# Optimization experiments

Hardware: AMD Instinct MI355X
Metric: run time of the kernel (lower is better)

The kernel has to match this reference:

```python
import jax, jax.numpy as jnp
from jax import lax

D_MODEL = 2048
BATCH = 2
SEQ = 4096
DEC_BATCH = 8
DEC_SEQ = 1
PAST_LEN = 16384

HEAD_DIM = 64
D_RWKV = D_MODEL // 2
D_ATT = D_MODEL - D_RWKV
D_MIX = D_RWKV + D_ATT
N_RWKV_HEADS = D_RWKV // HEAD_DIM
N_ATT_HEADS = D_ATT // HEAD_DIM
LORA_W = 96
LORA_A = 96
SHIFT_W = 3 * D_RWKV + LORA_W + LORA_A
D_IN = SHIFT_W + D_RWKV + 4 * D_ATT
DIL_PATTERNS = ((128, 1), (512, 4), (2048, 16))
WIN_MAX = max(w for w, _ in DIL_PATTERNS)
BLK = 128
RMS_EPS = 1e-6
GN_EPS = 64e-5
L2_EPS = 1e-12


def rms_norm(x, g, eps=RMS_EPS):
    x32 = x.astype(jnp.float32)
    return x32 * lax.rsqrt(jnp.mean(x32 * x32, axis=-1, keepdims=True) + eps) * g.astype(jnp.float32)


def alibi_slopes(n_heads):
    return 2.0 ** (-8.0 * jnp.arange(1, n_heads + 1, dtype=jnp.float32) / n_heads)


def wkv7_scan(S0, r, decay, k, v, a_vec, b_vec):
    def step(S, inp):
        r_t, w_t, k_t, v_t, a_t, b_t = inp
        sa = jnp.einsum('bhij,bhj->bhi', S, a_t)
        S = S * w_t[:, :, None, :] + sa[..., None] * b_t[:, :, None, :] + v_t[..., None] * k_t[:, :, None, :]
        y_t = jnp.einsum('bhij,bhj->bhi', S, r_t)
        return S, y_t
    xs = tuple(jnp.swapaxes(t, 0, 1) for t in (r, decay, k, v, a_vec, b_vec))
    S_T, ys = lax.scan(step, S0, xs)
    return S_T, jnp.swapaxes(ys, 0, 1)


def rwkv7_branch(zs_mix, g_r, S0, w0, w_up, a0, a_up, k_k, k_a, r_k, gn_w, gn_b):
    B, T, _ = zs_mix.shape
    heads = lambda t: t.reshape(B, T, N_RWKV_HEADS, HEAD_DIM)
    r = zs_mix[..., 0:D_RWKV]
    k = zs_mix[..., D_RWKV:2 * D_RWKV]
    v = zs_mix[..., 2 * D_RWKV:3 * D_RWKV]
    wd = zs_mix[..., 3 * D_RWKV:3 * D_RWKV + LORA_W]
    ad = zs_mix[..., 3 * D_RWKV + LORA_W:SHIFT_W]
    w_raw = w0 + jnp.tanh(wd) @ w_up.astype(jnp.float32)
    decay = jnp.exp(-jnp.exp(-jax.nn.softplus(-w_raw) - 0.5))
    a = jax.nn.sigmoid(a0 + ad @ a_up.astype(jnp.float32))
    kk = heads(k * k_k)
    kk = kk / jnp.maximum(jnp.sqrt(jnp.sum(kk * kk, axis=-1, keepdims=True)), L2_EPS)
    k = k * (1.0 + (a - 1.0) * k_a)
    rh, kh, vh, ah = heads(r), heads(k), heads(v), heads(a)
    S_T, y = wkv7_scan(S0, rh, heads(decay), kh, vh, -kk, kk * ah)
    mean = jnp.mean(y, axis=-1, keepdims=True)
    var = jnp.mean(jnp.square(y - mean), axis=-1, keepdims=True)
    y = ((y - mean) * lax.rsqrt(var + GN_EPS)).reshape(B, T, D_RWKV) * gn_w + gn_b
    y = y + (jnp.sum(rh * kh * r_k, axis=-1, keepdims=True) * vh).reshape(B, T, D_RWKV)
    return y * jax.nn.silu(g_r), S_T


def dilated_band_attention(q, k, v, slopes, window, dil):
    B, T, H, D = q.shape
    n_back = window // dil
    L = -(-T // dil)
    nb = -(-L // BLK)
    pad = nb * BLK * dil - T
    blockify = lambda t: jnp.pad(t, ((0, 0), (0, pad), (0, 0), (0, 0))).reshape(B, nb, BLK, dil, H, D)
    with_prev = lambda t: jnp.concatenate(
        [jnp.pad(t, ((0, 0), (1, 0), (0, 0), (0, 0), (0, 0), (0, 0)))[:, :-1], t], axis=2)
    qb = blockify(q)
    kc = with_prev(blockify(k))
    vc = with_prev(blockify(v))
    qi = jnp.arange(BLK)[:, None]
    kj = jnp.arange(2 * BLK)[None, :]
    off = BLK + qi - kj
    valid = ((off >= 0) & (off <= n_back))[None] & ((jnp.arange(nb)[:, None, None] > 0) | (kj[None] >= BLK))
    bias = -slopes[:, None, None] * (off * dil).astype(jnp.float32)[None]
    s = jnp.einsum('bnqrhd,bnkrhd->bnrhqk', qb, kc) + bias[None, None, None]
    s = jnp.where(valid[None, :, None, None], s, -jnp.inf)
    lse = jax.nn.logsumexp(s, axis=-1)
    p = jnp.exp(s - lse[..., None])
    o = jnp.einsum('bnrhqk,bnkrhd->bnqrhd', p, vc).reshape(B, nb * BLK * dil, H, D)[:, :T]
    lse = jnp.transpose(lse, (0, 1, 4, 2, 3)).reshape(B, nb * BLK * dil, H)[:, :T]
    return o, lse


def dilated_gather_attention(q, k_ext, v_ext, slopes, window, dil, buf):
    S = q.shape[1]
    n_keys = window // dil + 1
    offs = jnp.arange(n_keys) * dil
    idx = buf + jnp.arange(S)[:, None] - offs[None, :]
    valid = idx >= 0
    idx = jnp.maximum(idx, 0)
    kg = k_ext[:, idx]
    vg = v_ext[:, idx]
    s = jnp.einsum('bshd,bsjhd->bshj', q, kg) - slopes[None, None, :, None] * offs.astype(jnp.float32)[None, None, None, :]
    s = jnp.where(valid[None, :, None, :], s, -jnp.inf)
    lse = jax.nn.logsumexp(s, axis=-1)
    p = jnp.exp(s - lse[..., None])
    return jnp.einsum('bshj,bsjhd->bshd', p, vg), lse


def mixer_layer(x, shift_prev, S0, k_past, v_past, norm_w, w_in, mu_shift, w0, w_up, a0, a_up,
                k_k, k_a, r_k, gn_w, gn_b, q_norm, k_norm, w_out):
    B, T, _ = x.shape
    xn = rms_norm(x, norm_w).astype(w_in.dtype)
    z = jnp.einsum('btd,de->bte', xn, w_in).astype(jnp.float32)
    zs = z[..., :SHIFT_W]
    zs_prev = jnp.concatenate([shift_prev.astype(jnp.float32)[:, None], zs[:, :-1]], axis=1)
    zs_mix = zs + mu_shift.astype(jnp.float32) * (zs_prev - zs)
    o0 = SHIFT_W
    g_r = z[..., o0:o0 + D_RWKV]
    o0 += D_RWKV
    q = z[..., o0:o0 + D_ATT].reshape(B, T, N_ATT_HEADS, HEAD_DIM)
    ka = z[..., o0 + D_ATT:o0 + 2 * D_ATT].reshape(B, T, N_ATT_HEADS, HEAD_DIM)
    va = z[..., o0 + 2 * D_ATT:o0 + 3 * D_ATT].reshape(B, T, N_ATT_HEADS, HEAD_DIM)
    g_a = z[..., o0 + 3 * D_ATT:o0 + 4 * D_ATT]

    y_r, S_T = rwkv7_branch(zs_mix, g_r, S0, w0, w_up, a0, a_up, k_k, k_a, r_k, gn_w, gn_b)

    qn = rms_norm(q, q_norm) * (HEAD_DIM ** -0.5)
    kn = rms_norm(ka, k_norm)
    slopes = alibi_slopes(N_ATT_HEADS)
    if k_past is None:
        outs = [dilated_band_attention(qn, kn, va, slopes, w, d) for w, d in DIL_PATTERNS]
        keep = min(WIN_MAX, T)
        k_rows, v_rows = kn[:, T - keep:], va[:, T - keep:]
    else:
        buf = k_past.shape[1]
        k_ext = jnp.concatenate([k_past.astype(jnp.float32), kn], axis=1)
        v_ext = jnp.concatenate([v_past.astype(jnp.float32), va], axis=1)
        outs = [dilated_gather_attention(qn, k_ext, v_ext, slopes, w, d, buf) for w, d in DIL_PATTERNS]
        k_rows, v_rows = kn, va
    o_stack = jnp.stack([o for o, _ in outs])
    lse_stack = jnp.stack([l for _, l in outs])
    mix_w = jax.nn.softmax(lse_stack, axis=0)
    o_att = jnp.sum(mix_w[..., None] * o_stack, axis=0).reshape(B, T, D_ATT) * jax.nn.silu(g_a)

    mix = jnp.concatenate([y_r, o_att], axis=-1).astype(w_out.dtype)
    y = x + jnp.einsum('bte,ed->btd', mix, w_out).astype(x.dtype)
    return y, S_T, zs[:, -1], k_rows, v_rows


def setup_inputs(seed: int = 0) -> dict:
    key = jax.random.key(seed)
    ks = jax.random.split(key, 24)
    f32 = jnp.float32
    buf = min(WIN_MAX, PAST_LEN)
    nrm = lambda k, shape, s: s * jax.random.normal(k, shape, f32)
    return {
        'x_prompt': nrm(ks[0], (BATCH, SEQ, D_MODEL), 1.0),
        'x_sample': nrm(ks[1], (DEC_BATCH, DEC_SEQ, D_MODEL), 1.0),
        'state_wkv': nrm(ks[2], (DEC_BATCH, N_RWKV_HEADS, HEAD_DIM, HEAD_DIM), 0.3),
        'state_shift': nrm(ks[3], (DEC_BATCH, SHIFT_W), 1.0),
        'cache_k_win': nrm(ks[4], (DEC_BATCH, buf, N_ATT_HEADS, HEAD_DIM), 1.0),
        'cache_v_win': nrm(ks[5], (DEC_BATCH, buf, N_ATT_HEADS, HEAD_DIM), 1.0),
        'norm_w': 1.0 + nrm(ks[6], (D_MODEL,), 0.05),
        'w_in': nrm(ks[7], (D_MODEL, D_IN), D_MODEL ** -0.5),
        'mu_shift': jax.random.uniform(ks[8], (SHIFT_W,), f32, 0.0, 1.0),
        'w0': jax.random.uniform(ks[9], (D_RWKV,), f32, -2.5, 0.5),
        'w_up': nrm(ks[10], (LORA_W, D_RWKV), 0.5 * LORA_W ** -0.5),
        'a0': nrm(ks[11], (D_RWKV,), 0.5),
        'a_up': nrm(ks[12], (LORA_A, D_RWKV), 0.5 * LORA_A ** -0.5),
        'k_k': 0.85 + nrm(ks[13], (D_RWKV,), 0.05),
        'k_a': 1.0 + nrm(ks[14], (D_RWKV,), 0.05),
        'r_k': nrm(ks[15], (N_RWKV_HEADS, HEAD_DIM), 0.1),
        'gn_w': 1.0 + nrm(ks[16], (D_RWKV,), 0.05),
        'gn_b': nrm(ks[17], (D_RWKV,), 0.05),
        'q_norm': 1.0 + nrm(ks[18], (HEAD_DIM,), 0.05),
        'k_norm': 1.0 + nrm(ks[19], (HEAD_DIM,), 0.05),
        'w_out': nrm(ks[20], (D_MIX, D_MODEL), D_MIX ** -0.5),
    }


def reference(x_prompt, x_sample, state_wkv, state_shift, cache_k_win, cache_v_win,
              norm_w, w_in, mu_shift, w0, w_up, a0, a_up, k_k, k_a, r_k, gn_w, gn_b,
              q_norm, k_norm, w_out):
    weights = (norm_w, w_in, mu_shift, w0, w_up, a0, a_up, k_k, k_a, r_k, gn_w, gn_b, q_norm, k_norm, w_out)
    B = x_prompt.shape[0]
    shift0 = jnp.zeros((B, SHIFT_W), jnp.float32)
    S0 = jnp.zeros((B, N_RWKV_HEADS, HEAD_DIM, HEAD_DIM), jnp.float32)
    y_prompt, wkv_p, shift_p, k_p, v_p = mixer_layer(x_prompt, shift0, S0, None, None, *weights)
    y_sample, wkv_s, shift_s, k_s, v_s = mixer_layer(
        x_sample, state_shift, state_wkv.astype(jnp.float32), cache_k_win, cache_v_win, *weights)
    return (y_prompt, y_sample,
            wkv_p.astype(state_wkv.dtype), shift_p.astype(state_shift.dtype),
            k_p.astype(cache_k_win.dtype), v_p.astype(cache_v_win.dtype),
            wkv_s.astype(state_wkv.dtype), shift_s.astype(state_shift.dtype),
            k_s.astype(cache_k_win.dtype), v_s.astype(cache_v_win.dtype))
```

## Files before the change

### kernel.hip

```cpp
#define PROBE_DUP 0
#include <hip/hip_runtime.h>
#include <hip/hip_cooperative_groups.h>
#include <cstdio>
#include <cstdint>
namespace cg = cooperative_groups;
namespace pg8 {
#define PG8_LAS __attribute__((address_space(3)))
typedef unsigned short bf16_t;
typedef short bf16x8 __attribute__((ext_vector_type(8)));
typedef float f32x4 __attribute__((ext_vector_type(4)));
typedef unsigned u32x4 __attribute__((ext_vector_type(4)));
constexpr int BM = 256, BK = 64, HALF = 128, HTB = HALF * BK * 2, STAGE_BYTES = 8 * HTB, NXCD = 8, WGM = 8;
__host__ __device__ __forceinline__ int lds_byte(int r, int c) { const int st = (r >> 4) * 2 + (c >> 5), rr = r & 15, cc = c & 31, ob = rr * 64 + cc * 2; return st * 1024 + (ob ^ (((ob >> 9) & 1) << 5)); }
__host__ __device__ __forceinline__ void stage_rc(int b, int& R, int& C) { const int st = b / 1024, sb = b % 1024, swz = sb ^ (((sb >> 9) & 1) << 5); R = (st >> 1) * 16 + swz / 64; C = (st & 1) * 32 + (swz % 64) / 2; }
__host__ __device__ __forceinline__ int perm32(int rho) { const int n = rho >> 4, i = rho & 15; return 8 * (i >> 2) + 4 * n + (i & 3); }

struct Unit { int pm, pn; };
struct Gemm { const bf16_t* A; const bf16_t* Bt; int M, N, K; };

struct StaticOrder {
    int nM, nN, nwg, G, c;
    __host__ __device__ void init(int M, int N, int G_, int c_) { nM = M / BM; nN = N / BM; nwg = nM * nN; G = G_; c = c_; }
    __host__ __device__ bool next(int i, Unit& u) const {
        const long L = (long)i * G + c; if (L >= nwg) return false;
// ... 195 lines not shown
            for (int ai = 0; ai < 2; ++ai)
#pragma unroll
                for (int m = 0; m < 4; ++m) { const int row = rowb + ai * 128 + m * 16;
#pragma unroll
                    for (int bj = 0; bj < 2; ++bj) { const int col = sec * 1024 + lcb + bj * 32; const f32x4 v0 = acc[ai][bj][m][0], v1 = acc[ai][bj][m][1];
                        u32x4 w; w.x = pk2(v0[0], v0[1]); w.y = pk2(v0[2], v0[3]); w.z = pk2(v1[0], v1[1]); w.w = pk2(v1[2], v1[3]);
                        *(u32x4*)(zs + (size_t)row * SHW + col) = w;
                        shift_out(row, col, v0, v1); } }
        } else if (sec == 3 || sec == 7) {
            const int cb = (sec == 7 ? 1024 : 0) + lcb;
#pragma unroll
            for (int ai = 0; ai < 2; ++ai)
#pragma unroll
                for (int m = 0; m < 4; ++m) { const int row = rowb + ai * 128 + m * 16;
#pragma unroll
                    for (int bj = 0; bj < 2; ++bj) { const f32x4 v0 = acc[ai][bj][m][0], v1 = acc[ai][bj][m][1];
                        u32x4 w; w.x = pk2(silu_f(v0[0]), silu_f(v0[1])); w.y = pk2(silu_f(v0[2]), silu_f(v0[3])); w.z = pk2(silu_f(v1[0]), silu_f(v1[1])); w.w = pk2(silu_f(v1[2]), silu_f(v1[3]));
                        *(u32x4*)(mixg + (size_t)row * 2048 + cb + bj * 32) = w; } }
        } else if (sec == 6) {
#pragma unroll
            for (int ai = 0; ai < 2; ++ai)
#pragma unroll
                for (int m = 0; m < 4; ++m) { const int row = rowb + ai * 128 + m * 16;
                    float* dst = nullptr; const int t = row & (TSEQ - 1);
                    if (row < MP) { if (t >= 2048) dst = out + O_VP + ((size_t)((row >> 12) * 2048 + (t - 2048))) * 1024; }
                    else if (row < MTOT) dst = out + O_VS + (size_t)(row - MP) * 1024;
#pragma unroll
                    for (int bj = 0; bj < 2; ++bj) { const int col = lcb + bj * 32; const f32x4 v0 = acc[ai][bj][m][0], v1 = acc[ai][bj][m][1];
                        u32x4 w; w.x = pk2(v0[0], v0[1]); w.y = pk2(v0[2], v0[3]); w.z = pk2(v1[0], v1[1]); w.w = pk2(v1[2], v1[3]);
                        *(u32x4*)(va + (size_t)row * 1024 + col) = w;
                        if (dst) { *(f32x4*)(dst + col) = v0; *(f32x4*)(dst + col + 4) = v1; } } }
        } else {
            const bool isq = (sec == 4);
            const float* nwp = isq ? qnw : knw; const float sc = isq ? 0.125f : 1.0f;
            f32x4 nw[2][2];
#pragma unroll
            for (int bj = 0; bj < 2; ++bj) { nw[bj][0] = *(const f32x4*)(nwp + bj * 32 + fq * 8); nw[bj][1] = *(const f32x4*)(nwp + bj * 32 + fq * 8 + 4); }
            bf16_t* ob = isq ? qn : kn;
#pragma unroll
            for (int ai = 0; ai < 2; ++ai)
#pragma unroll
                for (int m = 0; m < 4; ++m) { const int row = rowb + ai * 128 + m * 16;
                    float ss = 0.f;
#pragma unroll
                    for (int bj = 0; bj < 2; ++bj)
#pragma unroll
                        for (int n = 0; n < 2; ++n) { const f32x4 x = acc[ai][bj][m][n]; ss += (x[0] * x[0] + x[1] * x[1]) + (x[2] * x[2] + x[3] * x[3]); }
                    ss += __shfl_xor(ss, 16); ss += __shfl_xor(ss, 32);
                    const float rs = rsqrtf(ss * (1.f / 64.f) + 1e-6f) * sc;
                    float* dst = nullptr; const int t = row & (TSEQ - 1);
                    if (!isq) { if (row < MP) { if (t >= 2048) dst = out + O_KP + ((size_t)((row >> 12) * 2048 + (t - 2048))) * 1024; }
                                else if (row < MTOT) dst = out + O_KS + (size_t)(row - MP) * 1024; }
#pragma unroll
                    for (int bj = 0; bj < 2; ++bj) { const int col = lcb + bj * 32; const f32x4 v0 = acc[ai][bj][m][0] * rs * nw[bj][0], v1 = acc[ai][bj][m][1] * rs * nw[bj][1];
                        u32x4 w; w.x = pk2(v0[0], v0[1]); w.y = pk2(v0[2], v0[3]); w.z = pk2(v1[0], v1[1]); w.w = pk2(v1[2], v1[3]);
                        *(u32x4*)(ob + (size_t)row * 1024 + col) = w;
                        if (dst) { *(f32x4*)(dst + col) = v0; *(f32x4*)(dst + col + 4) = v1; } } }
        }
    }
};
struct EpiOut {
    static constexpr bool PERM = true, AFTER_DRAIN = false;
    const float *xp, *xs; float* out;
    __device__ __forceinline__ void operator()(const f32x4 (&acc)[2][2][4][2], const pg8::Unit& u, int wr, int wc, int fr, int fq) const {
        const int rowb = u.pm * 256 + wr * 64 + fr, colb = u.pn * 256 + wc * 32 + fq * 8;
#pragma unroll
        for (int ai = 0; ai < 2; ++ai)
#pragma unroll
            for (int m = 0; m < 4; ++m) { const int row = rowb + ai * 128 + m * 16;
                const float* xr; float* orow;
                if (row < MP) { xr = xp + (size_t)row * DM; orow = out + O_Y + (size_t)row * DM; }
                else if (row < MTOT) { xr = xs + (size_t)(row - MP) * DM; orow = out + O_YS + (size_t)(row - MP) * DM; }
                else continue;
#pragma unroll
                for (int bj = 0; bj < 2; ++bj) { const int col = colb + bj * 128;
                    *(f32x4*)(orow + col) = acc[ai][bj][m][0] + *(const f32x4*)(xr + col);
                    *(f32x4*)(orow + col + 4) = acc[ai][bj][m][1] + *(const f32x4*)(xr + col + 4); } }
    }
};

__device__ __forceinline__ void p0_transpose_item(const float* W, int Nsrc, int src_n0, int k0, bf16_t* WT, int dst_row0, int Kdst, LAS float* scr, int lane) {
    if (src_n0 < 0) {
        const int c = lane & 7;
#pragma unroll
        for (int j = 0; j < 4; ++j) { const int n = (lane >> 3) + 8 * j; *(u32x4*)(WT + (size_t)(dst_row0 + n) * Kdst + k0 + 8 * c) = (u32x4){0u, 0u, 0u, 0u}; }
        return;
    }
#pragma unroll 8
    for (int i = 0; i < 32; ++i) { const int kk = 2 * i + (lane >> 5); scr[kk * 33 + (lane & 31)] = W[(size_t)(k0 + kk) * Nsrc + src_n0 + (lane & 31)]; }
    LDS_WAIT(); asm volatile("" ::: "memory");
    const int c = lane & 7;
#pragma unroll
    for (int j = 0; j < 4; ++j) { const int n = (lane >> 3) + 8 * j; const LAS float* s = scr + (8 * c) * 33 + n;
        u32x4 o; o.x = pk2(s[0 * 33], s[1 * 33]); o.y = pk2(s[2 * 33], s[3 * 33]); o.z = pk2(s[4 * 33], s[5 * 33]); o.w = pk2(s[6 * 33], s[7 * 33]);
        *(u32x4*)(WT + (size_t)(dst_row0 + n) * Kdst + k0 + 8 * c) = o; }
    LDS_WAIT(); asm volatile("" ::: "memory");
}
__device__ __forceinline__ int win_src_col(int n0) {
    const int T = n0 >> 8, p = n0 & 255;
    if (T < 32) { const int s = T >> 2, ts = T & 3, bj = p >> 7, wc = (p & 127) >> 5; const int lc = ts * 256 + wc * 64 + bj * 32;
        return (s < 3 ? s * 1024 : SHW + (s - 3) * 1024) + lc; }
    return p < 192 ? 3072 + p : -1;
}
__device__ __forceinline__ void p0_prologue(const float* xp, const float* xs, const float* nwp, const float* w_in, const float* w_up, const float* a_up, const float* w_out, unsigned char* ws, LAS unsigned char* lds, int G, int bx, int wave, int lane, int tid) {
    LAS float* scr = (LAS float*)(lds + wave * 16384);
    const int gw = bx * NW + wave, NGW = G * NW;
    bf16_t* winT = (bf16_t*)(ws + WS_WIN); bf16_t* woutT = (bf16_t*)(ws + WS_WOUT);
    constexpr int I_IN = 32 * (NPAD / 32), I_OUT = 32 * (DM / 32);
    for (int it = gw; it < I_IN + I_OUT; it += NGW) {
        if (it < I_IN) { const int kb = it / (NPAD / 32), nb = it % (NPAD / 32); p0_transpose_item(w_in, 8384, win_src_col(nb * 32), kb * 64, winT, nb * 32, DM, scr, lane); }
        else { const int r = it - I_IN; const int kb = r / (DM / 32), nb = r % (DM / 32); p0_transpose_item(w_out, DM, nb * 32, kb * 64, woutT, nb * 32, DM, scr, lane); }
    }
    { bf16_t* wupT = (bf16_t*)(ws + WS_WUP); bf16_t* aupT = (bf16_t*)(ws + WS_AUP);
      for (int i = bx * NT + tid; i < 2 * 1024 * 12; i += G * NT) { const int which = i / 12288, r = i % 12288, n = r / 12, c = r % 12;
          const float* W = which ? a_up : w_up; bf16_t* D = which ? aupT : wupT;
          u32x4 o; o.x = pk2(W[(8 * c + 0) * 1024 + n], W[(8 * c + 1) * 1024 + n]); o.y = pk2(W[(8 * c + 2) * 1024 + n], W[(8 * c + 3) * 1024 + n]);
          o.z = pk2(W[(8 * c + 4) * 1024 + n], W[(8 * c + 5) * 1024 + n]); o.w = pk2(W[(8 * c + 6) * 1024 + n], W[(8 * c + 7) * 1024 + n]);
          *(u32x4*)(D + n * 96 + 8 * c) = o; } }
    bf16_t* xn = (bf16_t*)(ws + WS_XN);
    for (int m = gw; m < MPAD; m += NGW) {
        u32x2* o8 = (u32x2*)(xn + (size_t)m * DM) + lane;
        if (m >= MTOT) {
#pragma unroll
            for (int j = 0; j < 8; ++j) o8[64 * j] = (u32x2){0u, 0u};
            continue; }
        const float* xrow = m < MP ? xp + (size_t)m * DM : xs + (size_t)(m - MP) * DM;
        const f32x4* xr = (const f32x4*)xrow + lane;
        f32x4 v[8]; float s = 0.f;
#pragma unroll
        for (int j = 0; j < 8; ++j) { v[j] = xr[64 * j]; s += (v[j].x * v[j].x + v[j].y * v[j].y) + (v[j].z * v[j].z + v[j].w * v[j].w); }
        const float rstd = rsqrtf(wave_sum(s) * (1.f / DM) + 1e-6f);
#pragma unroll
        for (int j = 0; j < 8; ++j) { const f32x4 g = ((const f32x4*)nwp)[lane + 64 * j]; const f32x4 y = v[j] * rstd * g;
            o8[64 * j] = (u32x2){pk2(y.x, y.y), pk2(y.z, y.w)}; }
    }
}
__device__ __forceinline__ size_t e_rec(int m, int h) { return m < MP ? ((size_t)((m >> 12) * 16 + h) * TSEQ + (m & (TSEQ - 1))) : ((size_t)32 * TSEQ + (size_t)(m - MP) * 16 + h); }
struct F8 { f32x4 a, b; };
__device__ __forceinline__ F8 ld_bf8(const bf16_t* p) { const u32x4 w = *(const u32x4*)p; F8 r; r.a = (f32x4){bflo(w.x), bfhi(w.x), bflo(w.y), bfhi(w.y)}; r.b = (f32x4){bflo(w.z), bfhi(w.z), bflo(w.w), bfhi(w.w)}; return r; }
__device__ __forceinline__ F8 ld_prev8(const bf16_t* zs, const float* sst, int m, int col) {
    F8 r;
    if (m >= MP) { const float* p = sst + (m - MP) * SHW + col; r.a = *(const f32x4*)p; r.b = *(const f32x4*)(p + 4); return r; }
    if ((m & (TSEQ - 1)) == 0) { r.a = (f32x4){0.f, 0.f, 0.f, 0.f}; r.b = r.a; return r; }
    return ld_bf8(zs + (size_t)(m - 1) * SHW + col);
}
__device__ __forceinline__ float ld_prev1(const bf16_t* zs, const float* sst, int m, int col) {
    if (m >= MP) return sst[(m - MP) * SHW + col];
    if ((m & (TSEQ - 1)) == 0) return 0.f;
    return bf2f(zs[(size_t)(m - 1) * SHW + col]);
}
__device__ __forceinline__ float tanh_f(float x) { return 1.f - 2.f / (1.f + __expf(2.f * x)); }
__device__ __forceinline__ bf16x8 pack_bf8(f32x4 a, f32x4 b) { u32x4 w; w.x = pk2(a[0], a[1]); w.y = pk2(a[2], a[3]); w.z = pk2(b[0], b[1]); w.w = pk2(b[2], b[3]); return __builtin_bit_cast(bf16x8, w); }

__device__ __forceinline__ void prep_unit(int tg, const bf16_t* zs, unsigned char* Eb, const bf16_t* wupT, const bf16_t* aupT, const float* sst, const float* mu,
                                          const float* w0, const float* a0, const float* k_k, const float* k_a, int wave, int lane) {
    const int q = lane & 15, g = lane >> 4;
    const bool samp = (tg >= 512);
    const int mA = samp ? MP + (q < 8 ? q : 7) : 16 * tg + q;
    bf16x8 Aw[3], Aa[3];
#pragma unroll
    for (int ks = 0; ks < 3; ++ks) {
        { const int col = 3072 + 32 * ks + 8 * g; const F8 c = ld_bf8(zs + (size_t)mA * SHW + col), p = ld_prev8(zs, sst, mA, col);
          const f32x4 m0 = *(const f32x4*)(mu + col), m1 = *(const f32x4*)(mu + col + 4);
          f32x4 xa = c.a + m0 * (p.a - c.a), xb = c.b + m1 * (p.b - c.b);
#pragma unroll
          for (int i = 0; i < 4; ++i) { xa[i] = tanh_f(xa[i]); xb[i] = tanh_f(xb[i]); }
          Aw[ks] = pack_bf8(xa, xb); }
        { const int col = 3168 + 32 * ks + 8 * g; const F8 c = ld_bf8(zs + (size_t)mA * SHW + col), p = ld_prev8(zs, sst, mA, col);
          const f32x4 m0 = *(const f32x4*)(mu + col), m1 = *(const f32x4*)(mu + col + 4);
          const f32x4 xa = c.a + m0 * (p.a - c.a), xb = c.b + m1 * (p.b - c.b);
          Aa[ks] = pack_bf8(xa, xb); }
    }
#pragma unroll 1
    for (int hh = 0; hh < 2; ++hh) {
        const int h = 2 * wave + hh;
        float kkr[4][4], av[4][4]; float ss[4] = {0.f, 0.f, 0.f, 0.f};
#pragma unroll
        for (int j = 0; j < 4; ++j) {
            const int ch = h * 64 + 16 * j + q;
            f32x4 cw = (f32x4){0.f, 0.f, 0.f, 0.f}, ca = cw;
#pragma unroll
            for (int ks = 0; ks < 3; ++ks) {
                const bf16x8 bw = *(const bf16x8*)(wupT + ch * 96 + 32 * ks + 8 * g), ba = *(const bf16x8*)(aupT + ch * 96 + 32 * ks + 8 * g);
                cw = __builtin_amdgcn_mfma_f32_16x16x32_bf16(Aw[ks], bw, cw, 0, 0, 0);
                ca = __builtin_amdgcn_mfma_f32_16x16x32_bf16(Aa[ks], ba, ca, 0, 0, 0);
            }
            const float w0c = w0[ch], a0c = a0[ch], kkc = k_k[ch], kac = k_a[ch], mur = mu[ch], muk = mu[1024 + ch], muv = mu[2048 + ch];
#pragma unroll
            for (int c = 0; c < 4; ++c) {
                const int tk = 4 * g + c; const int m = samp ? MP + (tk < 8 ? tk : 7) : 16 * tg + tk;
                const float a = sigmoid_f(a0c + ca[c]);
                const float ev = -expm1f(-0.60653065971f * sigmoid_f(w0c + cw[c]));
                const float rc = bf2f(zs[(size_t)m * SHW + ch]), kc = bf2f(zs[(size_t)m * SHW + 1024 + ch]), vc = bf2f(zs[(size_t)m * SHW + 2048 + ch]);
                const float rp = ld_prev1(zs, sst, m, ch), kp = ld_prev1(zs, sst, m, 1024 + ch), vp = ld_prev1(zs, sst, m, 2048 + ch);
                const float rv = rc + mur * (rp - rc), vv = vc + muv * (vp - vc);
                const float km = kc + muk * (kp - kc);
                const float kr = km * kkc; kkr[j][c] = kr; ss[c] += kr * kr; av[j][c] = a;
                if (!(samp && tk >= 8)) { h16* e = (h16*)(Eb + e_rec(m, h) * ESTRIDE) + 16 * j + q;
                    e[0] = (h16)ev; e[64] = (h16)(km * (1.f + (a - 1.f) * kac)); e[256] = (h16)rv; e[320] = (h16)vv; }
            }
            asm volatile("" ::: "memory");
        }
#pragma unroll
        for (int c = 0; c < 4; ++c) { float s = ss[c]; s += __shfl_xor(s, 1); s += __shfl_xor(s, 2); s += __shfl_xor(s, 4); s += __shfl_xor(s, 8); ss[c] = 1.f / fmaxf(sqrtf(s), 1e-12f); }
#pragma unroll
        for (int c = 0; c < 4; ++c) {
            const int tk = 4 * g + c; if (samp && tk >= 8) continue;
            const int m = samp ? MP + tk : 16 * tg + tk;
            h16* e = (h16*)(Eb + e_rec(m, h) * ESTRIDE);
#pragma unroll
            for (int j = 0; j < 4; ++j) { const int cl = 16 * j + q; const float kk = kkr[j][c] * ss[c];
                e[128 + cl] = (h16)(-kk); e[192 + cl] = (h16)(kk * av[j][c]); }
        }
    }
}

__device__ __forceinline__ s16x4 tr_read(LAS unsigned char* p) { return __builtin_bit_cast(s16x4, __builtin_amdgcn_ds_read_tr16_b64_v4i16((LAS s16x4*)p)); }
constexpr int ACC_PITCH = 68;
__device__ __forceinline__ void attn_unit(int unit, const bf16_t* qn, const bf16_t* kn, const bf16_t* va, const bf16_t* mixg, bf16_t* mixo, LAS unsigned char* lds, int wave, int lane, int tid) {
    const int b = unit >> 8, h = (unit >> 4) & 15, sp = unit & 15;
    const int mb = b * TSEQ, tb = sp * 256;
    LAS float* accL = (LAS float*)lds; LAS float* mL = (LAS float*)(lds + 256 * ACC_PITCH * 4); LAS float* lL = mL + 256;
    LAS unsigned char* vst = lds + 256 * ACC_PITCH * 4 + 2048 + wave * 2304;
    const int q = lane & 15, g = lane >> 4;
    const float slope = exp2f(-0.5f * (float)(h + 1));
#pragma unroll 1
    for (int p = 0; p < 3; ++p) {
        const int d = p == 0 ? 1 : (p == 1 ? 4 : 16);
        const float sd = slope * (float)d;
#pragma unroll 1
        for (int tt = 0; tt < 2; ++tt) {
            const int tile = 2 * wave + tt;
            const int base = p == 0 ? 16 * tile : (p == 1 ? 64 * (tile >> 2) + (tile & 3) : tile);
            const int tok0 = tb + base;
            const bf16_t* qp = qn + (size_t)(mb + tok0 + q * d) * 1024 + h * 64 + 8 * g;
            const bf16x8 qa = *(const bf16x8*)qp, qb = *(const bf16x8*)(qp + 32);
            float m_run = -INFINITY, l_run = 0.f;
            f32x4 O[4];
#pragma unroll
            for (int i = 0; i < 4; ++i) O[i] = (f32x4){0.f, 0.f, 0.f, 0.f};
#pragma unroll 1
            for (int ks = 0; ks < 9; ++ks) {
                int kt = tok0 + (16 * ks + q - 128) * d; kt = kt < 0 ? 0 : kt;
                const bf16_t* kp = kn + (size_t)(mb + kt) * 1024 + h * 64 + 8 * g;
                const bf16x8 ka = *(const bf16x8*)kp, kb = *(const bf16x8*)(kp + 32);
                int vt = tok0 + (16 * ks + (lane >> 2) - 128) * d; vt = vt < 0 ? 0 : vt;
                const bf16_t* vp = va + (size_t)(mb + vt) * 1024 + h * 64 + 16 * (lane & 3);
                const u32x4 v0 = *(const u32x4*)vp, v1 = *(const u32x4*)(vp + 8);
                asm volatile("" ::: "memory");
                *(LAS u32x4*)(vst + (lane >> 2) * 144 + (lane & 3) * 32) = v0; *(LAS u32x4*)(vst + (lane >> 2) * 144 + (lane & 3) * 32 + 16) = v1;
                f32x4 S = (f32x4){0.f, 0.f, 0.f, 0.f};
                S = __builtin_amdgcn_mfma_f32_16x16x32_bf16(ka, qa, S, 0, 0, 0);
                S = __builtin_amdgcn_mfma_f32_16x16x32_bf16(kb, qb, S, 0, 0, 0);
                float s[4]; float mx = -INFINITY;
#pragma unroll
                for (int c = 0; c < 4; ++c) { const int ki = 16 * ks + 4 * g + c; const int off = q + 128 - ki; const int ktok = tok0 + (ki - 128) * d;
                    const bool valid = (off >= 0) && (off <= 128) && (ktok >= 0);
                    s[c] = valid ? S[c] - sd * (float)off : -INFINITY; mx = fmaxf(mx, s[c]); }
                mx = fmaxf(mx, __shfl_xor(mx, 16)); mx = fmaxf(mx, __shfl_xor(mx, 32));
                const float m_new = fmaxf(m_run, mx);
                float sc = 1.f, pe[4] = {0.f, 0.f, 0.f, 0.f};
                if (m_new > -INFINITY) { sc = __expf(m_run - m_new);
#pragma unroll
                    for (int c = 0; c < 4; ++c) pe[c] = __expf(s[c] - m_new); }
                l_run = l_run * sc + ((pe[0] + pe[1]) + (pe[2] + pe[3])); m_run = m_new;
#pragma unroll
                for (int i = 0; i < 4; ++i) O[i] = O[i] * sc;
                u32x2 pw; pw.x = pk2(pe[0], pe[1]); pw.y = pk2(pe[2], pe[3]);
                const s16x4 pb = __builtin_bit_cast(s16x4, pw);
                LDS_WAIT(); asm volatile("" ::: "memory");
#pragma unroll
                for (int blk = 0; blk < 4; ++blk) {
                    const s16x4 vtr = tr_read(vst + (4 * g + ((lane & 15) >> 2)) * 144 + (16 * blk + 4 * (lane & 3)) * 2);
                    O[blk] = __builtin_amdgcn_mfma_f32_16x16x16bf16_1k(vtr, pb, O[blk], 0, 0, 0);
                }
                LDS_WAIT(); asm volatile("" ::: "memory");
            }
            l_run += __shfl_xor(l_run, 16); l_run += __shfl_xor(l_run, 32);
            const int ti = base + q * d;
            LAS float* ar = accL + ti * ACC_PITCH + 4 * g;
            if (p == 0) {
#pragma unroll
                for (int blk = 0; blk < 4; ++blk) *(LAS f32x4*)(ar + 16 * blk) = O[blk];
                if (g == 0) { mL[ti] = m_run; lL[ti] = l_run; }
            } else {
                const float mo = mL[ti], lo = lL[ti];
                const float mn = fmaxf(mo, m_run), ao = __expf(mo - mn), an = __expf(m_run - mn);
#pragma unroll
                for (int blk = 0; blk < 4; ++blk) { const f32x4 old = *(LAS f32x4*)(ar + 16 * blk); *(LAS f32x4*)(ar + 16 * blk) = old * ao + O[blk] * an; }
                LDS_WAIT(); asm volatile("" ::: "memory");
                if (g == 0) { mL[ti] = mn; lL[ti] = lo * ao + l_run * an; }
            }
        }
        __syncthreads();
    }
    {
        const int ti = tid >> 1, hf = tid & 1;
        const float inv = 1.f / lL[ti];
        const size_t go = (size_t)(mb + tb + ti) * 2048 + 1024 + h * 64 + 32 * hf; const bf16_t* gp = mixg + go; bf16_t* op = mixo + go;
        const LAS float* ar = accL + ti * ACC_PITCH + 32 * hf;
#pragma unroll
        for (int c8 = 0; c8 < 4; ++c8) { const F8 gt = ld_bf8(gp + 8 * c8); const f32x4 o0 = *(const LAS f32x4*)(ar + 8 * c8) * inv * gt.a, o1 = *(const LAS f32x4*)(ar + 8 * c8 + 4) * inv * gt.b;
            u32x4 w; w.x = pk2(o0[0], o0[1]); w.y = pk2(o0[2], o0[3]); w.z = pk2(o1[0], o1[1]); w.w = pk2(o1[2], o1[3]);
            *(u32x4*)(op + 8 * c8) = w; }
    }
    __syncthreads();
}

constexpr int SA_KC = 26, SA_NKC = 5, SA_NPART = 15, SA_TASKS = 128 * SA_NPART, SA_PSTRIDE = 66;
__device__ __forceinline__ void attn_sample_part(int task, const bf16_t* qn, const bf16_t* kn, const bf16_t* va, const float* ck, const float* cv, float* part, int lane) {
    const int sbh = task / SA_NPART, pk = task % SA_NPART, p = pk / SA_NKC, kc = pk % SA_NKC;
    const int sb = sbh >> 4, h = sbh & 15, m = MP + sb; const int d = p == 0 ? 1 : (p == 1 ? 4 : 16);
    const float ql = bf2f(qn[(size_t)m * 1024 + h * 64 + lane]);
    const float slope = exp2f(-0.5f * (float)(h + 1));
    float kv[SA_KC];
#pragma unroll
    for (int jj = 0; jj < SA_KC; ++jj) { const int j = SA_KC * kc + jj; const int jc = j > 128 ? 128 : j;
        kv[jj] = (jc == 0) ? bf2f(kn[(size_t)m * 1024 + h * 64 + lane]) : ck[(((size_t)sb * 2048 + (2048 - jc * d)) * 16 + h) * 64 + lane]; }
    float sc[SA_KC]; float mx = -INFINITY;
#pragma unroll
    for (int jj = 0; jj < SA_KC; ++jj) { const int j = SA_KC * kc + jj; const float dot = wave_sum(ql * kv[jj]);
        sc[jj] = (j <= 128) ? dot - slope * (float)(j * d) : -INFINITY; mx = fmaxf(mx, sc[jj]); }
#pragma unroll
    for (int jj = 0; jj < SA_KC; ++jj) { const int j = SA_KC * kc + jj; const int jc = j > 128 ? 128 : j;
        kv[jj] = (jc == 0) ? bf2f(va[(size_t)m * 1024 + h * 64 + lane]) : cv[(((size_t)sb * 2048 + (2048 - jc * d)) * 16 + h) * 64 + lane]; }
    float o = 0.f, l = 0.f;
#pragma unroll
    for (int jj = 0; jj < SA_KC; ++jj) { const float pe = __expf(sc[jj] - mx); l += pe; o = fmaf(pe, kv[jj], o); }
    float* pp = part + (size_t)task * SA_PSTRIDE;
    pp[lane] = o; if (lane == 0) { pp[64] = mx; pp[65] = l; }
}
__device__ __forceinline__ void attn_sample_combine(int sbh, const float* part, bf16_t* mixg, int lane) {
    const float* pp = part + (size_t)sbh * SA_NPART * SA_PSTRIDE;
    float M = -INFINITY;
#pragma unroll
    for (int i = 0; i < SA_NPART; ++i) M = fmaxf(M, pp[i * SA_PSTRIDE + 64]);
    float o = 0.f, l = 0.f;
#pragma unroll
    for (int i = 0; i < SA_NPART; ++i) { const float w = __expf(pp[i * SA_PSTRIDE + 64] - M); o = fmaf(w, pp[i * SA_PSTRIDE + lane], o); l = fmaf(w, pp[i * SA_PSTRIDE + 65], l); }
    const size_t go = (size_t)(MP + (sbh >> 4)) * 2048 + 1024 + (sbh & 15) * 64 + lane;
    mixg[go] = (bf16_t)f2bf(o / l * bf2f(mixg[go]));
}

template <int CTRL> __device__ __forceinline__ float dpp_mov(float v) { return __builtin_bit_cast(float, __builtin_amdgcn_update_dpp(0, __builtin_bit_cast(int, v), CTRL, 0xF, 0xF, true)); }
__device__ __forceinline__ float red16(float v) { v += dpp_mov<0xB1>(v); v += dpp_mov<0x4E>(v); v += dpp_mov<0x141>(v); v += dpp_mov<0x140>(v); return v; }
struct StepIn { h16x4 w, k, a, b, r; h16 v; };
__device__ __forceinline__ float do_step(float (&S)[4], const StepIn& in) {
    float sa = 0.f;
#pragma unroll
    for (int c = 0; c < 4; ++c) sa = fmaf(S[c], (float)in.a[c], sa);
    sa = red16(sa);
    const float v = (float)in.v; float y = 0.f;
#pragma unroll
    for (int c = 0; c < 4; ++c) { float t = fmaf(v, (float)in.k[c], S[c]); asm("" : "+v"(t)); t = fmaf(sa, (float)in.b[c], t); asm("" : "+v"(t));
        S[c] = fmaf(-(float)in.w[c], S[c], t); asm("" : "+v"(S[c])); y = fmaf(S[c], (float)in.r[c], y); }
    return red16(y);
}
__device__ __forceinline__ void scan_one(const unsigned char* rec, int rq, const float* S0, float* Sout, float* yp, int lane) {
    const int rr = lane >> 4, jq = lane & 15, i = 4 * rq + rr;
    float S[4]; { const f32x4 s = *(const f32x4*)(S0 + i * 64 + 4 * jq); S[0] = s.x; S[1] = s.y; S[2] = s.z; S[3] = s.w; }
    StepIn in; in.w = *(const h16x4*)(rec + jq * 8); in.k = *(const h16x4*)(rec + 128 + jq * 8); in.a = *(const h16x4*)(rec + 256 + jq * 8); in.b = *(const h16x4*)(rec + 384 + jq * 8);
    in.r = *(const h16x4*)(rec + 512 + jq * 8); in.v = *(const h16*)(rec + 640 + i * 2);
    const float y = do_step(S, in); if (jq == 0) yp[i] = y;
    *(f32x4*)(Sout + i * 64 + 4 * jq) = (f32x4){S[0], S[1], S[2], S[3]};
}
constexpr int SC_CH = 32, SC_CHB = SC_CH * ESTRIDE, SC_NCH = TSEQ / SC_CH;
__device__ __forceinline__ void scan_pair(int pair, const unsigned char* Eb, float* out, float* yraw, LAS unsigned char* lds, int wave, int lane) {
    const int bh = pair >> 3, rq = ((pair & 7) << 1) + (wave & 1);
    const unsigned char* base = Eb + (size_t)bh * TSEQ * ESTRIDE;
    const int rr = lane >> 4, jq = lane & 15, i = 4 * rq + rr;
    float S[4] = {0.f, 0.f, 0.f, 0.f};
    float* yp = yraw + (size_t)((bh >> 4) * TSEQ) * 1024 + (bh & 15) * 64 + i;
#define SC_ISSUE(kc) do { const int _kc = (kc) < SC_NCH ? (kc) : SC_NCH - 1; const unsigned char* _g = base + (size_t)_kc * SC_CHB; LAS unsigned char* _l = lds + ((kc) & 3) * SC_CHB; \
        _Pragma("unroll") for (int _p = 0; _p < 4; ++_p) { const int _x = (4 * (wave - 2) + _p) * 64; \
            __builtin_amdgcn_global_load_lds((const unsigned*)(_g + (size_t)(_x + lane) * 16), (LAS unsigned*)(_l + _x * 16), 16, 0, 0); } } while (0)
    if (wave >= 2) { SC_ISSUE(0); SC_ISSUE(1); SC_ISSUE(2); asm volatile("s_waitcnt vmcnt(8)" ::: "memory"); }
    __builtin_amdgcn_s_barrier(); asm volatile("" ::: "memory");
#pragma unroll 1
    for (int k = 0; k < SC_NCH; ++k) {
        if (wave >= 2) { SC_ISSUE(k + 3); asm volatile("s_waitcnt vmcnt(8)" ::: "memory"); }
        else {
            const LAS unsigned char* bp = lds + (k & 3) * SC_CHB;
#pragma unroll 8
            for (int s = 0; s < SC_CH; ++s) {
                const LAS unsigned char* p = bp + s * ESTRIDE;
                StepIn in; in.w = *(const LAS h16x4*)(p + jq * 8); in.k = *(const LAS h16x4*)(p + 128 + jq * 8); in.a = *(const LAS h16x4*)(p + 256 + jq * 8); in.b = *(const LAS h16x4*)(p + 384 + jq * 8);
                in.r = *(const LAS h16x4*)(p + 512 + jq * 8); in.v = *(const LAS h16*)(p + 640 + i * 2);
                const float y = do_step(S, in); yp[(size_t)(k * SC_CH + s) * 1024] = y;
            }
        }
        asm volatile("" ::: "memory"); __builtin_amdgcn_s_barrier(); asm volatile("" ::: "memory");
    }
    if (wave >= 2) asm volatile("s_waitcnt vmcnt(0)" ::: "memory");
    if (wave < 2) *(f32x4*)(out + O_WKVP + (size_t)bh * 4096 + i * 64 + 4 * jq) = (f32x4){S[0], S[1], S[2], S[3]};
    __builtin_amdgcn_s_barrier(); asm volatile("" ::: "memory");
#undef SC_ISSUE
}

template <int CTRL> __device__ __forceinline__ float dpp_mov(float v);
__device__ __forceinline__ float quad_sum(float v) { v += dpp_mov<0xB1>(v); v += dpp_mov<0x4E>(v); return v; }
__device__ __forceinline__ void fin_token(int m, const float* yraw, const unsigned char* Eb, bf16_t* mixg, const float* gn_w, const float* gn_b, const float* r_k, int lane) {
// ... 114 lines not shown
```

Before: 1.179 ms.

## Transpose prep MFMA for vectorized per-token stores; prefetch next K/V tile in attention

The RWKV prep unit swaps the MFMA operand roles so each lane holds one token and four consecutive channels. Parameter loads, token-shift reads and the E-record writes then become 4-wide vector accesses instead of scalar ones, and the L2-norm reduction needs only two cross-lane shuffles instead of four. Separately, the attention inner loop now loads the next key/value tile into registers before the current one is consumed, so global-load latency overlaps with compute. The cost is extra register pressure and one redundant load of the last tile.

```diff
diff --git a/kernel.hip b/kernel.hip
--- a/kernel.hip
+++ b/kernel.hip
@@ -371,65 +371,69 @@
 __device__ __forceinline__ float tanh_f(float x) { return 1.f - 2.f / (1.f + __expf(2.f * x)); }
 __device__ __forceinline__ bf16x8 pack_bf8(f32x4 a, f32x4 b) { u32x4 w; w.x = pk2(a[0], a[1]); w.y = pk2(a[2], a[3]); w.z = pk2(b[0], b[1]); w.w = pk2(b[2], b[3]); return __builtin_bit_cast(bf16x8, w); }
 
+struct F4 { float v[4]; };
+__device__ __forceinline__ f32x4 ld_bf4(const bf16_t* p) { const u32x2 w = *(const u32x2*)p; return (f32x4){bflo(w.x), bfhi(w.x), bflo(w.y), bfhi(w.y)}; }
+__device__ __forceinline__ f32x4 ld_prev4(const bf16_t* zs, const float* sst, int m, int col) {
+    if (m >= MP) return *(const f32x4*)(sst + (m - MP) * SHW + col);
+    if ((m & (TSEQ - 1)) == 0) return (f32x4){0.f, 0.f, 0.f, 0.f};
+    return ld_bf4(zs + (size_t)(m - 1) * SHW + col);
+}
+typedef _Float16 h16x4s __attribute__((ext_vector_type(4)));
+__device__ __forceinline__ void st_h4(unsigned char* p, f32x4 v) { h16x4s h; h[0] = (h16)v[0]; h[1] = (h16)v[1]; h[2] = (h16)v[2]; h[3] = (h16)v[3]; *(h16x4s*)p = h; }
 __device__ __forceinline__ void prep_unit(int tg, const bf16_t* zs, unsigned char* Eb, const bf16_t* wupT, const bf16_t* aupT, const float* sst, const float* mu,
                                           const float* w0, const float* a0, const float* k_k, const float* k_a, int wave, int lane) {
     const int q = lane & 15, g = lane >> 4;
     const bool samp = (tg >= 512);
-    const int mA = samp ? MP + (q < 8 ? q : 7) : 16 * tg + q;
-    bf16x8 Aw[3], Aa[3];
+    const int m = samp ? MP + (q < 8 ? q : 7) : 16 * tg + q;
+    const bool wr_ok = !(samp && q >= 8);
+    bf16x8 Bw[3], Ba[3];
 #pragma unroll
     for (int ks = 0; ks < 3; ++ks) {
-        { const int col = 3072 + 32 * ks + 8 * g; const F8 c = ld_bf8(zs + (size_t)mA * SHW + col), p = ld_prev8(zs, sst, mA, col);
+        { const int col = 3072 + 32 * ks + 8 * g; const F8 c = ld_bf8(zs + (size_t)m * SHW + col), p = ld_prev8(zs, sst, m, col);
           const f32x4 m0 = *(const f32x4*)(mu + col), m1 = *(const f32x4*)(mu + col + 4);
           f32x4 xa = c.a + m0 * (p.a - c.a), xb = c.b + m1 * (p.b - c.b);
 #pragma unroll
           for (int i = 0; i < 4; ++i) { xa[i] = tanh_f(xa[i]); xb[i] = tanh_f(xb[i]); }
-          Aw[ks] = pack_bf8(xa, xb); }
-        { const int col = 3168 + 32 * ks + 8 * g; const F8 c = ld_bf8(zs + (size_t)mA * SHW + col), p = ld_prev8(zs, sst, mA, col);
+          Bw[ks] = pack_bf8(xa, xb); }
+        { const int col = 3168 + 32 * ks + 8 * g; const F8 c = ld_bf8(zs + (size_t)m * SHW + col), p = ld_prev8(zs, sst, m, col);
           const f32x4 m0 = *(const f32x4*)(mu + col), m1 = *(const f32x4*)(mu + col + 4);
           const f32x4 xa = c.a + m0 * (p.a - c.a), xb = c.b + m1 * (p.b - c.b);
-          Aa[ks] = pack_bf8(xa, xb); }
+          Ba[ks] = pack_bf8(xa, xb); }
     }
 #pragma unroll 1
     for (int hh = 0; hh < 2; ++hh) {
         const int h = 2 * wave + hh;
-        float kkr[4][4], av[4][4]; float ss[4] = {0.f, 0.f, 0.f, 0.f};
+        unsigned char* erec = Eb + e_rec(m, h) * ESTRIDE;
+        f32x4 kkr[4], av[4]; float ss = 0.f;
 #pragma unroll
         for (int j = 0; j < 4; ++j) {
-            const int ch = h * 64 + 16 * j + q;
+            const int chA = h * 64 + 16 * j + q;
+            const int ch = h * 64 + 16 * j + 4 * g;
             f32x4 cw = (f32x4){0.f, 0.f, 0.f, 0.f}, ca = cw;
 #pragma unroll
             for (int ks = 0; ks < 3; ++ks) {
-                const bf16x8 bw = *(const bf16x8*)(wupT + ch * 96 + 32 * ks + 8 * g), ba = *(const bf16x8*)(aupT + ch * 96 + 32 * ks + 8 * g);
-                cw = __builtin_amdgcn_mfma_f32_16x16x32_bf16(Aw[ks], bw, cw, 0, 0, 0);
-                ca = __builtin_amdgcn_mfma_f32_16x16x32_bf16(Aa[ks], ba, ca, 0, 0, 0);
+                const bf16x8 aw = *(const bf16x8*)(wupT + chA * 96 + 32 * ks + 8 * g), aa = *(const bf16x8*)(aupT + chA * 96 + 32 * ks + 8 * g);
+                cw = __builtin_amdgcn_mfma_f32_16x16x32_bf16(aw, Bw[ks], cw, 0, 0, 0);
+                ca = __builtin_amdgcn_mfma_f32_16x16x32_bf16(aa, Ba[ks], ca, 0, 0, 0);
             }
-            const float w0c = w0[ch], a0c = a0[ch], kkc = k_k[ch], kac = k_a[ch], mur = mu[ch], muk = mu[1024 + ch], muv = mu[2048 + ch];
-#pragma unroll
-            for (int c = 0; c < 4; ++c) {
-                const int tk = 4 * g + c; const int m = samp ? MP + (tk < 8 ? tk : 7) : 16 * tg + tk;
-                const float a = sigmoid_f(a0c + ca[c]);
-                const float ev = -expm1f(-0.60653065971f * sigmoid_f(w0c + cw[c]));
-                const float rc = bf2f(zs[(size_t)m * SHW + ch]), kc = bf2f(zs[(size_t)m * SHW + 1024 + ch]), vc = bf2f(zs[(size_t)m * SHW + 2048 + ch]);
-                const float rp = ld_prev1(zs, sst, m, ch), kp = ld_prev1(zs, sst, m, 1024 + ch), vp = ld_prev1(zs, sst, m, 2048 + ch);
-                const float rv = rc + mur * (rp - rc), vv = vc + muv * (vp - vc);
-                const float km = kc + muk * (kp - kc);
-                const float kr = km * kkc; kkr[j][c] = kr; ss[c] += kr * kr; av[j][c] = a;
-                if (!(samp && tk >= 8)) { h16* e = (h16*)(Eb + e_rec(m, h) * ESTRIDE) + 16 * j + q;
-                    e[0] = (h16)ev; e[64] = (h16)(km * (1.f + (a - 1.f) * kac)); e[256] = (h16)rv; e[320] = (h16)vv; }
-            }
-            asm volatile("" ::: "memory");
+            const f32x4 w0c = *(const f32x4*)(w0 + ch), a0c = *(const f32x4*)(a0 + ch), kkc = *(const f32x4*)(k_k + ch), kac = *(const f32x4*)(k_a + ch);
+            const f32x4 mur = *(const f32x4*)(mu + ch), muk = *(const f32x4*)(mu + 1024 + ch), muv = *(const f32x4*)(mu + 2048 + ch);
+            const f32x4 rc = ld_bf4(zs + (size_t)m * SHW + ch), kc = ld_bf4(zs + (size_t)m * SHW + 1024 + ch), vc = ld_bf4(zs + (size_t)m * SHW + 2048 + ch);
+            const f32x4 rp = ld_prev4(zs, sst, m, ch), kp = ld_prev4(zs, sst, m, 1024 + ch), vp = ld_prev4(zs, sst, m, 2048 + ch);
+            const f32x4 rv = rc + mur * (rp - rc), vv = vc + muv * (vp - vc), km = kc + muk * (kp - kc);
+            f32x4 a, u;
+#pragma unroll
+            for (int c = 0; c < 4; ++c) { a[c] = sigmoid_f(a0c[c] + ca[c]); u[c] = -expm1f(-0.60653065971f * sigmoid_f(w0c[c] + cw[c])); }
+            const f32x4 kr = km * kkc; kkr[j] = kr; av[j] = a; ss += (kr[0] * kr[0] + kr[1] * kr[1]) + (kr[2] * kr[2] + kr[3] * kr[3]);
+            if (wr_ok) { unsigned char* e = erec + (16 * j + 4 * g) * 2;
+                st_h4(e, u); st_h4(e + 128, km * (1.f + (a - 1.f) * kac)); st_h4(e + 512, rv); st_h4(e + 640, vv); }
         }
-#pragma unroll
-        for (int c = 0; c < 4; ++c) { float s = ss[c]; s += __shfl_xor(s, 1); s += __shfl_xor(s, 2); s += __shfl_xor(s, 4); s += __shfl_xor(s, 8); ss[c] = 1.f / fmaxf(sqrtf(s), 1e-12f); }
-#pragma unroll
-        for (int c = 0; c < 4; ++c) {
-            const int tk = 4 * g + c; if (samp && tk >= 8) continue;
-            const int m = samp ? MP + tk : 16 * tg + tk;
-            h16* e = (h16*)(Eb + e_rec(m, h) * ESTRIDE);
-#pragma unroll
-            for (int j = 0; j < 4; ++j) { const int cl = 16 * j + q; const float kk = kkr[j][c] * ss[c];
-                e[128 + cl] = (h16)(-kk); e[192 + cl] = (h16)(kk * av[j][c]); }
+        ss += __shfl_xor(ss, 16); ss += __shfl_xor(ss, 32);
+        const float inv = 1.f / fmaxf(sqrtf(ss), 1e-12f);
+        if (wr_ok) {
+#pragma unroll
+            for (int j = 0; j < 4; ++j) { unsigned char* e = erec + (16 * j + 4 * g) * 2; const f32x4 kk = kkr[j] * inv;
+                st_h4(e + 256, -kk); st_h4(e + 384, kk * av[j]); }
         }
     }
 }
@@ -458,14 +462,15 @@
             f32x4 O[4];
 #pragma unroll
             for (int i = 0; i < 4; ++i) O[i] = (f32x4){0.f, 0.f, 0.f, 0.f};
+#define AT_LOADKV(KS, KA, KB, V0, V1) do { int _kt = tok0 + (16 * (KS) + q - 128) * d; _kt = _kt < 0 ? 0 : _kt; const bf16_t* _kp = kn + (size_t)(mb + _kt) * 1024 + h * 64 + 8 * g; \
+                KA = *(const bf16x8*)_kp; KB = *(const bf16x8*)(_kp + 32); int _vt = tok0 + (16 * (KS) + (lane >> 2) - 128) * d; _vt = _vt < 0 ? 0 : _vt; \
+                const bf16_t* _vp = va + (size_t)(mb + _vt) * 1024 + h * 64 + 16 * (lane & 3); V0 = *(const u32x4*)_vp; V1 = *(const u32x4*)(_vp + 8); } while (0)
+            bf16x8 nka, nkb; u32x4 nv0, nv1;
+            AT_LOADKV(0, nka, nkb, nv0, nv1);
 #pragma unroll 1
             for (int ks = 0; ks < 9; ++ks) {
-                int kt = tok0 + (16 * ks + q - 128) * d; kt = kt < 0 ? 0 : kt;
-                const bf16_t* kp = kn + (size_t)(mb + kt) * 1024 + h * 64 + 8 * g;
-                const bf16x8 ka = *(const bf16x8*)kp, kb = *(const bf16x8*)(kp + 32);
-                int vt = tok0 + (16 * ks + (lane >> 2) - 128) * d; vt = vt < 0 ? 0 : vt;
-                const bf16_t* vp = va + (size_t)(mb + vt) * 1024 + h * 64 + 16 * (lane & 3);
-                const u32x4 v0 = *(const u32x4*)vp, v1 = *(const u32x4*)(vp + 8);
+                const bf16x8 ka = nka, kb = nkb; const u32x4 v0 = nv0, v1 = nv1;
+                { const int kn1 = ks < 8 ? ks + 1 : 8; AT_LOADKV(kn1, nka, nkb, nv0, nv1); }
                 asm volatile("" ::: "memory");
                 *(LAS u32x4*)(vst + (lane >> 2) * 144 + (lane & 3) * 32) = v0; *(LAS u32x4*)(vst + (lane >> 2) * 144 + (lane & 3) * 32 + 16) = v1;
                 f32x4 S = (f32x4){0.f, 0.f, 0.f, 0.f};
```

After: 1.165 ms. Within noise of the previous version (-1.2%).
